# Kernel tuning notes

Measured on AMD Instinct MI355X. Metric: run time of the kernel, lower is better.

The kernel has to match this reference:

```python
"""Hybrid diffusion / flow-matching backbone: 2 trunk layers over latent tokens with a context prefix.

Inputs:
  x     (BATCH, SEQ, D_MODEL)     noisy latent tokens, flattened grid (row = t // GRID_W, col = t % GRID_W)
  c     (BATCH, D_MODEL)          per-sample conditioning (timestep + pooled condition)
  ctx   (BATCH, CTX_LEN, D_MODEL) context tokens (un-noised prefix through the same trunk)
  c_ctx (D_MODEL,)                learned constant modulation vector for context tokens
Output:
  (BATCH, SEQ, D_MODEL) latent stream after DEPTH layers.

Even layers: GQA attention (QK RMS-norm, 2-D axial rotary) || chunked spatial-gating MLP, one combined
input projection, SiLU gate path, one output projection. Odd layers: grouped 2-D Fourier mixing with SiLU
gate path. Every layer: adaLN shift/scale/gate, DeepNorm post-LayerNorm residual.
"""
import jax, jax.numpy as jnp
from jax import lax

D_MODEL = 1024
BATCH = 16
SEQ = 2048
DEPTH = 2

CTX_LEN = 256
GRID_W = 64
EXPAND = 2
D_INNER = EXPAND * D_MODEL
HEAD_DIM = 128
A_WIDTH = D_INNER // 2
N_Q_HEADS = A_WIDTH // HEAD_DIM
N_KV_HEADS = 2
Q_PER_KV = N_Q_HEADS // N_KV_HEADS
KV_WIDTH = N_KV_HEADS * HEAD_DIM
B_WIDTH = D_INNER - A_WIDTH
CHUNK = 128
B_GROUP_DIM = 128
B_GROUPS = B_WIDTH // B_GROUP_DIM
C_GROUP_DIM = 128
C_GROUPS = D_INNER // C_GROUP_DIM
Q_BLOCK = 128
ROPE_THETA = 10000.0
EVEN_SPLITS = (A_WIDTH, A_WIDTH + KV_WIDTH, A_WIDTH + 2 * KV_WIDTH,
               A_WIDTH + 2 * KV_WIDTH + B_WIDTH, A_WIDTH + 2 * KV_WIDTH + 2 * B_WIDTH)
EVEN_IN = A_WIDTH + 2 * KV_WIDTH + 2 * B_WIDTH + D_INNER
ODD_IN = 2 * D_INNER
N_EVEN = (DEPTH + 1) // 2
N_ODD = DEPTH // 2
ALPHA = (2 * DEPTH) ** 0.25
BETA = (8 * DEPTH) ** -0.25
EPS = 1e-6
MOD_INIT = 0.5


def layer_norm(x, g=None, b=None):
    x32 = x.astype(jnp.float32)
    mu = jnp.mean(x32, axis=-1, keepdims=True)
    var = jnp.mean(jnp.square(x32 - mu), axis=-1, keepdims=True)
    y = (x32 - mu) * lax.rsqrt(var + EPS)
    if g is not None:
        y = y * g.astype(jnp.float32) + b.astype(jnp.float32)
    return y.astype(x.dtype)


def rms_norm(x, g):
    x32 = x.astype(jnp.float32)
    y = x32 * lax.rsqrt(jnp.mean(jnp.square(x32), axis=-1, keepdims=True) + EPS)
    return (y * g.astype(jnp.float32)).astype(x.dtype)


def adaln(cond, w_mod, b_mod):
    h = jax.nn.silu(cond) @ w_mod + b_mod
    return jnp.split(h, 3, axis=-1)


def modulate(x, shift, scale):
    return layer_norm(x) * (1.0 + scale) + shift


def axial_rope_tables(n_tokens, dtype):
    rows = n_tokens // GRID_W
    r, cl = jnp.meshgrid(jnp.arange(rows), jnp.arange(GRID_W), indexing="ij")
    row = r.reshape(-1).astype(jnp.float32)
    col = cl.reshape(-1).astype(jnp.float32)
    n_pairs_axis = HEAD_DIM // 4
    inv_freq = ROPE_THETA ** (-jnp.arange(n_pairs_axis, dtype=jnp.float32) / n_pairs_axis)
    ang = jnp.concatenate([row[:, None] * inv_freq, col[:, None] * inv_freq], axis=-1)
    return jnp.cos(ang).astype(dtype), jnp.sin(ang).astype(dtype)


def apply_rope(x, cos, sin):
    half = HEAD_DIM // 2
    x1, x2 = x[..., :half], x[..., half:]
    cs, sn = cos[:, None, :], sin[:, None, :]
    return jnp.concatenate([x1 * cs - x2 * sn, x2 * cs + x1 * sn], axis=-1)


def attend_blocked(q, k, v):
    bsz, t = q.shape[0], q.shape[1]
    nblk = t // Q_BLOCK
    qb = q.reshape(bsz, nblk, Q_BLOCK, N_KV_HEADS, Q_PER_KV, HEAD_DIM).transpose(1, 0, 2, 3, 4, 5)
    scale = HEAD_DIM ** -0.5

    def one_block(qblk):
        s = jnp.einsum("bqkgd,bskd->bkgqs", qblk, k).astype(jnp.float32) * scale
        p = jax.nn.softmax(s, axis=-1).astype(v.dtype)
        return jnp.einsum("bkgqs,bskd->bqkgd", p, v)

    o = lax.map(one_block, qb)
    return o.transpose(1, 0, 2, 3, 4, 5).reshape(bsz, t, N_Q_HEADS * HEAD_DIM)


def chunk_spatial_gate(u, v, ln_g, ln_b, w_s, b_s):
    bsz, t = v.shape[0], v.shape[1]
    vn = layer_norm(v, ln_g, ln_b).reshape(bsz, t // CHUNK, CHUNK, B_GROUPS, B_GROUP_DIM)
    mixed = jnp.einsum("gpq,bnqgc->bnpgc", w_s, vn) + b_s.T[:, :, None]
    return u * mixed.reshape(bsz, t, B_WIDTH)


def fourier_mix(h):
    bsz, t, w = h.shape
    hg = h.astype(jnp.float32).reshape(bsz, t, C_GROUPS, C_GROUP_DIM)
    f = jnp.fft.fft2(hg, axes=(1, 3), norm="ortho").real
    return f.reshape(bsz, t, w).astype(h.dtype)


def even_project(h, w_in, q_g, k_g):
    bsz, t = h.shape[0], h.shape[1]
    z = h @ w_in
    q, k, v, bu, bv, g = jnp.split(z, EVEN_SPLITS, axis=-1)
    q = rms_norm(q.reshape(bsz, t, N_Q_HEADS, HEAD_DIM), q_g)
    k = rms_norm(k.reshape(bsz, t, N_KV_HEADS, HEAD_DIM), k_g)
    v = v.reshape(bsz, t, N_KV_HEADS, HEAD_DIM)
    return q, k, v, jax.nn.gelu(bu), jax.nn.gelu(bv), g


def even_layer(x, ctx, c, c_ctx, w_mod, b_mod, post_g, post_b, w_in, q_g, k_g,
               v_ln_g, v_ln_b, w_s, b_s, w_out, cos, sin, update_ctx):
    sh, sc, gt = adaln(c, w_mod, b_mod)
    sh_c, sc_c, gt_c = adaln(c_ctx, w_mod, b_mod)
    m = modulate(x, sh[:, None], sc[:, None])
    mc = modulate(ctx, sh_c, sc_c)
    q, k, v, bu, bv, g = even_project(m, w_in, q_g, k_g)
    qc, kc, vc, buc, bvc, gc = even_project(mc, w_in, q_g, k_g)
    q = apply_rope(q, cos, sin)
    k = apply_rope(k, cos, sin)
    a = attend_blocked(q, jnp.concatenate([kc, k], axis=1), jnp.concatenate([vc, v], axis=1))
    s = chunk_spatial_gate(bu, bv, v_ln_g, v_ln_b, w_s, b_s)
    y = (jnp.concatenate([a, s], axis=-1) * jax.nn.silu(g)) @ w_out
    x_new = layer_norm(ALPHA * x + gt[:, None] * y, post_g, post_b)
    if update_ctx:
        ac = attend_blocked(qc, kc, vc)
        scx = chunk_spatial_gate(buc, bvc, v_ln_g, v_ln_b, w_s, b_s)
        yc = (jnp.concatenate([ac, scx], axis=-1) * jax.nn.silu(gc)) @ w_out
        ctx = layer_norm(ALPHA * ctx + gt_c * yc, post_g, post_b)
    return x_new, ctx


def odd_stream(h_in, shift, scale, gate, w_in, w_out, post_g, post_b):
    m = modulate(h_in, shift, scale)
    hb, g = jnp.split(m @ w_in, 2, axis=-1)
    y = (fourier_mix(hb) * jax.nn.silu(g)) @ w_out
    return layer_norm(ALPHA * h_in + gate * y, post_g, post_b)


def odd_layer(x, ctx, c, c_ctx, w_mod, b_mod, post_g, post_b, w_in, w_out, update_ctx):
    sh, sc, gt = adaln(c, w_mod, b_mod)
    x_new = odd_stream(x, sh[:, None], sc[:, None], gt[:, None], w_in, w_out, post_g, post_b)
    if update_ctx:
        sh_c, sc_c, gt_c = adaln(c_ctx, w_mod, b_mod)
        ctx = odd_stream(ctx, sh_c, sc_c, gt_c, w_in, w_out, post_g, post_b)
    return x_new, ctx


def setup_inputs(seed: int = 0) -> dict:
    key = jax.random.key(seed)
    ks = jax.random.split(key, 20)
    f32 = jnp.float32
    nrm = lambda k, shape, s: jax.random.normal(k, shape, f32) * s
    return {
        "x": nrm(ks[0], (BATCH, SEQ, D_MODEL), 1.0),
        "c": nrm(ks[1], (BATCH, D_MODEL), 1.0),
        "ctx": nrm(ks[2], (BATCH, CTX_LEN, D_MODEL), 1.0),
        "c_ctx": nrm(ks[3], (D_MODEL,), 1.0),
        "w_mod": nrm(ks[4], (DEPTH, D_MODEL, 3 * D_MODEL), MOD_INIT * D_MODEL ** -0.5),
        "b_mod": nrm(ks[5], (DEPTH, 3 * D_MODEL), 0.01),
        "post_ln_g": 1.0 + nrm(ks[6], (DEPTH, D_MODEL), 0.01),
        "post_ln_b": nrm(ks[7], (DEPTH, D_MODEL), 0.01),
        "even_w_in": nrm(ks[8], (N_EVEN, D_MODEL, EVEN_IN), D_MODEL ** -0.5),
        "even_q_norm": 1.0 + nrm(ks[9], (N_EVEN, HEAD_DIM), 0.01),
        "even_k_norm": 1.0 + nrm(ks[10], (N_EVEN, HEAD_DIM), 0.01),
        "even_v_ln_g": 1.0 + nrm(ks[11], (N_EVEN, B_WIDTH), 0.01),
        "even_v_ln_b": nrm(ks[12], (N_EVEN, B_WIDTH), 0.01),
        "even_w_s": nrm(ks[13], (N_EVEN, B_GROUPS, CHUNK, CHUNK), CHUNK ** -0.5),
        "even_b_s": 1.0 + nrm(ks[14], (N_EVEN, B_GROUPS, CHUNK), 0.01),
        "even_w_out": nrm(ks[15], (N_EVEN, D_INNER, D_MODEL), BETA * D_INNER ** -0.5),
        "odd_w_in": nrm(ks[16], (N_ODD, D_MODEL, ODD_IN), D_MODEL ** -0.5),
        "odd_w_out": nrm(ks[17], (N_ODD, D_INNER, D_MODEL), BETA * D_INNER ** -0.5),
    }


def reference(x, c, ctx, c_ctx, w_mod, b_mod, post_ln_g, post_ln_b, even_w_in, even_q_norm,
              even_k_norm, even_v_ln_g, even_v_ln_b, even_w_s, even_b_s, even_w_out,
              odd_w_in, odd_w_out):
    cos, sin = axial_rope_tables(x.shape[1], x.dtype)
    for l in range(DEPTH):
        update_ctx = l < DEPTH - 1
        i = l // 2
        if l % 2 == 0:
            x, ctx = even_layer(x, ctx, c, c_ctx, w_mod[l], b_mod[l], post_ln_g[l], post_ln_b[l],
                                even_w_in[i], even_q_norm[i], even_k_norm[i], even_v_ln_g[i],
                                even_v_ln_b[i], even_w_s[i], even_b_s[i], even_w_out[i],
                                cos, sin, update_ctx)
        else:
            x, ctx = odd_layer(x, ctx, c, c_ctx, w_mod[l], b_mod[l], post_ln_g[l], post_ln_b[l],
                               odd_w_in[i], odd_w_out[i], update_ctx)
    return x
```

## Files before the change

### kernel.hip

```cpp
#include <hip/hip_runtime.h>
#include <hip/hip_cooperative_groups.h>
#include <cstdio>
#include <cstdint>
namespace cg = cooperative_groups;

typedef unsigned short bf16_t;
using bf16x8 = __attribute__((ext_vector_type(8))) short;
using s16x4  = __attribute__((ext_vector_type(4))) short;
using f32x16 = __attribute__((ext_vector_type(16))) float;
using u32x4  = __attribute__((ext_vector_type(4))) unsigned;
using u32x2  = __attribute__((ext_vector_type(2))) unsigned;

constexpr int DM = 1024, NB = 16, SEQ = 2048, CTXL = 256, SKV = SEQ + CTXL;
constexpr int NTOK = NB * SEQ;
constexpr int NCTX = NB * CTXL;
constexpr int EVEN_IN = 5632, ODD_IN = 4096, DIN = 2048;
constexpr float ALPHA = 1.4142135623730951f;
constexpr float EPS = 1e-6f;

constexpr size_t MiB = 1ull << 20;
constexpr size_t OFF_WT_EIN = 0, OFF_WT_EOUT = 11 * MiB, OFF_WT_OIN = 15 * MiB, OFF_WT_OOUT = 23 * MiB;
constexpr size_t OFF_TAB_C = 27 * MiB, OFF_TAB_S = 30 * MiB, OFF_SMALL = 33 * MiB;
constexpr size_t OFF_CDM = OFF_SMALL, OFF_CDP = OFF_SMALL + 64 * 1024, OFF_WSB = OFF_SMALL + 128 * 1024;
constexpr size_t OFF_ROPE = OFF_SMALL + 384 * 1024, OFF_MOD = OFF_SMALL + 512 * 1024, OFF_XM = OFF_SMALL + 1024 * 1024;
// ... 203 lines not shown
          acc[mi][nj][4 * q + 2], acc[mi][nj][4 * q + 3]);
}

template <class F>
__device__ __forceinline__ void epi_foreach(const f32x16 (&acc)[2][2], F&& f) {
  const int tid = tid_fresh(), wid = tid >> 6, lane = tid & 63, r32 = lane & 31, hi = lane >> 5, wm = wid >> 1, wn = wid & 1;
#pragma unroll
  for (int mi = 0; mi < 2; ++mi)
#pragma unroll
    for (int nj = 0; nj < 2; ++nj)
#pragma unroll
      for (int q = 0; q < 4; ++q)
        f(wm * 64 + mi * 32 + r32, nj * 64 + wn * 32 + q * 8 + hi * 4, acc[mi][nj][4 * q + 0], acc[mi][nj][4 * q + 1],
          acc[mi][nj][4 * q + 2], acc[mi][nj][4 * q + 3]);
}
__device__ __forceinline__ void st_bf4(bf16_t* p, float a, float b, float c, float d) {
  u32x2 w = {cvtpk(a, b), cvtpk(c, d)}; *(u32x2*)p = w;
}

__device__ __forceinline__ void tr_tile(const float* src, bf16_t* dst, int K, int N, int kt, int nt, float* tile) {
  const int tid = tid_fresh(), k0 = kt * 64, n0 = nt * 64;
#pragma unroll
  for (int j = 0; j < 8; ++j) { const int e = j * 512 + tid, r = e >> 6, c = e & 63; tile[r * 65 + c] = src[(size_t)(k0 + r) * N + n0 + c]; }
  __syncthreads();
  const int rn = tid >> 3, ck = (tid & 7) * 8;
  const float v0 = tile[(ck + 0) * 65 + rn], v1 = tile[(ck + 1) * 65 + rn], v2 = tile[(ck + 2) * 65 + rn], v3 = tile[(ck + 3) * 65 + rn];
  const float v4 = tile[(ck + 4) * 65 + rn], v5 = tile[(ck + 5) * 65 + rn], v6 = tile[(ck + 6) * 65 + rn], v7 = tile[(ck + 7) * 65 + rn];
  u32x4 w = {cvtpk(v0, v1), cvtpk(v2, v3), cvtpk(v4, v5), cvtpk(v6, v7)};
  *(u32x4*)(dst + (size_t)(n0 + rn) * K + k0 + ck) = w;
  __syncthreads();
}

__device__ __forceinline__ void phase0(const Params& p, char* smem) {
  const int tid = tid_fresh(), G = gridDim.x, bid = blockIdx.x;
  char* ws = p.ws;
  {
    float* s = (float*)smem;
    float* part = (float*)(smem + 17 * 1024 * 4);
    float* MOD = (float*)(ws + OFF_MOD);
    for (int u = bid; u < 96; u += G) {
      const int l = u / 48, j0 = (u % 48) * 64;
      for (int e = tid; e < 17 * 1024; e += 512) { const int r = e >> 10, k = e & 1023; const float cv = (r < 16) ? p.c[r * 1024 + k] : p.c_ctx[k]; s[e] = silu_f(cv); }
      __syncthreads();
      const int col = tid & 63, ks = tid >> 6;
      float a0 = 0, a1 = 0, a2 = 0, a3 = 0, a4 = 0, a5 = 0, a6 = 0, a7 = 0, a8 = 0, a9 = 0, a10 = 0, a11 = 0, a12 = 0, a13 = 0, a14 = 0, a15 = 0, a16 = 0;
      const float* w = p.w_mod + (size_t)l * 1024 * 3072 + j0 + col;
#pragma unroll 4
      for (int k = ks * 128; k < ks * 128 + 128; ++k) {
        const float wv = w[(size_t)k * 3072];
        a0 += s[0 * 1024 + k] * wv; a1 += s[1 * 1024 + k] * wv; a2 += s[2 * 1024 + k] * wv; a3 += s[3 * 1024 + k] * wv;
        a4 += s[4 * 1024 + k] * wv; a5 += s[5 * 1024 + k] * wv; a6 += s[6 * 1024 + k] * wv; a7 += s[7 * 1024 + k] * wv;
        a8 += s[8 * 1024 + k] * wv; a9 += s[9 * 1024 + k] * wv; a10 += s[10 * 1024 + k] * wv; a11 += s[11 * 1024 + k] * wv;
        a12 += s[12 * 1024 + k] * wv; a13 += s[13 * 1024 + k] * wv; a14 += s[14 * 1024 + k] * wv; a15 += s[15 * 1024 + k] * wv;
        a16 += s[16 * 1024 + k] * wv;
      }
      float* pp = part + ks * 17 * 64 + col;
      pp[0 * 64] = a0; pp[1 * 64] = a1; pp[2 * 64] = a2; pp[3 * 64] = a3; pp[4 * 64] = a4; pp[5 * 64] = a5; pp[6 * 64] = a6; pp[7 * 64] = a7;
      pp[8 * 64] = a8; pp[9 * 64] = a9; pp[10 * 64] = a10; pp[11 * 64] = a11; pp[12 * 64] = a12; pp[13 * 64] = a13; pp[14 * 64] = a14; pp[15 * 64] = a15;
      pp[16 * 64] = a16;
      __syncthreads();
      for (int e = tid; e < 17 * 64; e += 512) {
        const int r = e >> 6, cc = e & 63;
        float t = p.b_mod[l * 3072 + j0 + cc];
#pragma unroll
        for (int q = 0; q < 8; ++q) t += part[q * 17 * 64 + r * 64 + cc];
        MOD[(size_t)(l * 17 + r) * 3072 + j0 + cc] = t;
      }
      __syncthreads();
    }
  }
  {
    float* tile = (float*)smem;
    constexpr int T0 = 16 * 88, T1 = 32 * 16, T2 = 16 * 64, T3 = 32 * 16;
    for (int u = bid; u < T0 + T1 + T2 + T3; u += G) {
      if (u < T0) tr_tile(p.e_w_in, (bf16_t*)(ws + OFF_WT_EIN), 1024, EVEN_IN, u / 88, u % 88, tile);
      else if (u < T0 + T1) { const int v = u - T0; tr_tile(p.e_w_out, (bf16_t*)(ws + OFF_WT_EOUT), 2048, 1024, v / 16, v % 16, tile); }
      else if (u < T0 + T1 + T2) { const int v = u - T0 - T1; tr_tile(p.o_w_in, (bf16_t*)(ws + OFF_WT_OIN), 1024, ODD_IN, v / 64, v % 64, tile); }
      else { const int v = u - T0 - T1 - T2; tr_tile(p.o_w_out, (bf16_t*)(ws + OFF_WT_OOUT), 2048, 1024, v / 16, v % 16, tile); }
    }
  }
  {
    const long gt = (long)bid * 512 + tid, gn = (long)G * 512;
    bf16_t* TC = (bf16_t*)(ws + OFF_TAB_C); bf16_t* TS = (bf16_t*)(ws + OFF_TAB_S);
    for (long e = gt; e < 1280L * 1024; e += gn) {
      const int tp = (int)(e >> 10), t = (int)(e & 1023);
      float v = 0.f;
      if (tp <= 1024) { const int m = (tp * t) & 2047; v = cospif((float)m * (1.f / 1024.f)); }
      TC[e] = f2bf(v);
    }
    for (long e = gt; e < 1024L * 1024; e += gn) {
      const int tp = (int)(e >> 10), t = (int)(e & 1023);
      const int m = (tp * t) & 2047;
      TS[e] = f2bf(sinpif((float)m * (1.f / 1024.f)));
    }
    bf16_t* CDM = (bf16_t*)(ws + OFF_CDM); bf16_t* CDP = (bf16_t*)(ws + OFF_CDP);
    for (long e = gt; e < 128L * 256; e += gn) {
      const int cp = (int)(e >> 8), k = (int)(e & 255);
      const int m = (cp * (k & 127)) & 127;
      const float x = (float)m * (1.f / 64.f);
      float vm, vp;
      if (k < 128) { vm = cospif(x); vp = vm; } else { vp = sinpif(x); vm = -vp; }
      CDM[e] = f2bf(vm); CDP[e] = f2bf(vp);
    }
    bf16_t* WSB = (bf16_t*)(ws + OFF_WSB);
    for (long e = gt; e < 8L * 128 * 128; e += gn) WSB[e] = f2bf(p.e_ws[e]);
    float2* ROPE = (float2*)(ws + OFF_ROPE);
    for (long e = gt; e < 64L * 32; e += gn) {
      const int pos = (int)(e >> 5), i = (int)(e & 31);
      const float inv = powf(10000.f, -(float)i / 32.f);
      const float ang = (float)pos * inv;
      ROPE[e] = make_float2(cosf(ang), sinf(ang));
    }
  }
}

__device__ __forceinline__ void ln_rows_modulate(const float* src, bf16_t* dst, int nrows, int rows_per_b, const float* mod17, int fixed_row) {
  const int tid = tid_fresh(), wid = tid >> 6, lane = tid & 63;
  const int gw = blockIdx.x * 8 + wid, nw = gridDim.x * 8;
  float4 n0, n1, n2, n3;
  { const int r0 = gw < nrows ? gw : 0; const float4* ps = (const float4*)(src + (size_t)r0 * 1024); n0 = ps[lane]; n1 = ps[lane + 64]; n2 = ps[lane + 128]; n3 = ps[lane + 192]; }
  for (int row = gw; row < nrows; row += nw) {
    float4 v0 = n0, v1 = n1, v2 = n2, v3 = n3;
    { const int nr = (row + nw < nrows) ? row + nw : row;
      const float4* ps = (const float4*)(src + (size_t)nr * 1024); n0 = ps[lane]; n1 = ps[lane + 64]; n2 = ps[lane + 128]; n3 = ps[lane + 192]; }
    float s = v0.x + v0.y + v0.z + v0.w + v1.x + v1.y + v1.z + v1.w + v2.x + v2.y + v2.z + v2.w + v3.x + v3.y + v3.z + v3.w;
    const float mu = wave_sum(s) * (1.f / 1024.f);
    v0.x -= mu; v0.y -= mu; v0.z -= mu; v0.w -= mu; v1.x -= mu; v1.y -= mu; v1.z -= mu; v1.w -= mu;
    v2.x -= mu; v2.y -= mu; v2.z -= mu; v2.w -= mu; v3.x -= mu; v3.y -= mu; v3.z -= mu; v3.w -= mu;
    float q = v0.x * v0.x + v0.y * v0.y + v0.z * v0.z + v0.w * v0.w + v1.x * v1.x + v1.y * v1.y + v1.z * v1.z + v1.w * v1.w +
              v2.x * v2.x + v2.y * v2.y + v2.z * v2.z + v2.w * v2.w + v3.x * v3.x + v3.y * v3.y + v3.z * v3.z + v3.w * v3.w;
    const float rstd = rsqrtf(wave_sum(q) * (1.f / 1024.f) + EPS);
    const int mr = (fixed_row >= 0) ? fixed_row : (row / rows_per_b);
    const float* md = mod17 + (size_t)mr * 3072;
    bf16_t* pd = dst + (size_t)row * 1024;
#define MODST(V, J) { const int col = (lane + 64 * J) * 4; const float4 sh = *(const float4*)(md + col); const float4 sc = *(const float4*)(md + 1024 + col); \
      st_bf4(pd + col, V.x * rstd * (1.f + sc.x) + sh.x, V.y * rstd * (1.f + sc.y) + sh.y, V.z * rstd * (1.f + sc.z) + sh.z, V.w * rstd * (1.f + sc.w) + sh.w); }
    MODST(v0, 0) MODST(v1, 1) MODST(v2, 2) MODST(v3, 3)
#undef MODST
  }
}

__device__ __forceinline__ void phase2(const Params& p, char* smem) {
  char* ws = p.ws;
  const bf16_t* M0 = (const bf16_t*)(ws + OFF_M0); const bf16_t* MC = (const bf16_t*)(ws + OFF_MC);
  const bf16_t* WT = (const bf16_t*)(ws + OFF_WT_EIN);
  bf16_t* Q = (bf16_t*)(ws + OFF_Q); bf16_t* KA = (bf16_t*)(ws + OFF_KALL); bf16_t* VA = (bf16_t*)(ws + OFF_VALL);
  bf16_t* BU = (bf16_t*)(ws + OFF_BU); bf16_t* BV = (bf16_t*)(ws + OFF_BV); bf16_t* SG = (bf16_t*)(ws + OFF_SG);
  const float2* ROPE = (const float2*)(ws + OFF_ROPE);
  const int tid = tid_fresh(), wid = tid >> 6, lane = tid & 63, r32 = lane & 31, hi = lane >> 5, wm = wid >> 1, wn = wid & 1;
  const int lb = logical_block();
  for (int u = lb; u < 2816 + 32; u += gridDim.x) {
    const bool isctx = (u >= 2816);
    int mt, nt;
    if (!isctx) { mt = u / 22; nt = u % 22; } else { const int v = u - 2816; mt = v >> 1; nt = 4 + (v & 1); }
    const bf16_t* A = (isctx ? MC : M0) + (size_t)mt * 256 * 1024;
    f32x16 acc[2][4];
    gemm2(mkPlain(A, 1024), mkPlain(WT + (size_t)nt * 256 * 1024, 1024), 16, smem, acc);
    if (nt < 5) {
      const bool isq = nt < 4;
      const int head = isq ? (nt * 2 + wn) : wn;
      const float* gv = isq ? p.e_qn : p.e_kn;
#pragma unroll
      for (int mi = 0; mi < 2; ++mi) {
        float ss = 0.f;
#pragma unroll
        for (int nj = 0; nj < 4; ++nj)
#pragma unroll
          for (int r = 0; r < 16; ++r) ss += acc[mi][nj][r] * acc[mi][nj][r];
        ss += __shfl_xor(ss, 32);
        const float rstd = rsqrtf(ss * (1.f / 128.f) + EPS);
        const int row = wm * 64 + mi * 32 + r32;
        int t = 0; size_t obase;
        if (!isctx) {
          const int b = mt >> 3; t = (mt & 7) * 256 + row;
          if (isq) obase = ((size_t)(b * SEQ + t) * 8 + head) * 128;
          else obase = ((size_t)(b * SKV + CTXL + t) * 2 + head) * 128;
// ... 422 lines not shown
  const int lb = logical_block();
  volatile LAS unsigned* xst = (volatile LAS unsigned*)(smem + LDS_RED + 2048);
  if (tid_fresh() < 4) xst[tid_fresh()] = 0u;
  __syncthreads();
  XcdBarrier xbar = xcd_barrier_post((unsigned*)(ws + OFF_XBAR), xst);
  if (PLO < PHI) grid.sync();

  if (PLO <= 0 && 0 <= PHI) {
  phase0(p, smem);
  }
  if (PLO <= 0 && 0 < PHI) { GSYNC(); }
  if (PLO <= 1 && 1 <= PHI) {

  ln_rows_modulate(p.x, (bf16_t*)(ws + OFF_M0), NTOK, SEQ, MOD, -1);
  ln_rows_modulate(p.ctx, (bf16_t*)(ws + OFF_MC), NCTX, CTXL, MOD, 16);
  }
  if (PLO <= 1 && 1 < PHI) { GSYNC(); }
  if (PLO <= 2 && 2 <= PHI) {

  phase2(p, smem);
  }
  if (PLO <= 2 && 2 < PHI) { GSYNC(); }
  if (PLO <= 3 && 3 <= PHI) {

  for (int u = lb; u < 1024; u += gridDim.x) {
      const int grp = u >> 5, j = u & 31, b = grp >> 1, kvh = grp & 1, hq = kvh * 4 + (j >> 3), qb = j & 7;
      const bf16_t* Qb = (const bf16_t*)(ws + OFF_Q) + ((size_t)(b * SEQ + qb * 256) * 8 + hq) * 128;
      const bf16_t* Kh = (const bf16_t*)(ws + OFF_KALL) + ((size_t)b * SKV * 2 + kvh) * 128;
      const bf16_t* Vh = (const bf16_t*)(ws + OFF_VALL) + ((size_t)b * SKV * 2 + kvh) * 128;
      bf16_t* GO = (bf16_t*)(ws + OFF_SG) + (size_t)(b * SEQ + qb * 256) * 2048 + hq * 128;
      att::attn_body(Qb, Kh, Vh, GO, SKV, smem);
  }
  for (int v = lb; v < 256; v += gridDim.x) chunk_gate_unit(p, v >> 4, v & 15, smem);
  }
  if (PLO <= 3 && 3 < PHI) { GSYNC(); }
  if (PLO <= 4 && 4 <= PHI) {

  out_proj((const bf16_t*)(ws + OFF_SG), (const bf16_t*)(ws + OFF_WT_EOUT), MOD, (bf16_t*)(ws + OFF_YG), smem);
  }
  if (PLO <= 4 && 4 < PHI) { GSYNC(); }
  if (PLO <= 5 && 5 <= PHI) {

  post_ln_rows(p.x, (const bf16_t*)(ws + OFF_YG), (float*)(ws + OFF_Q), p.post_g, p.post_b, (bf16_t*)(ws + OFF_M0), MOD + 17 * 3072);
  }
  if (PLO <= 5 && 5 < PHI) { GSYNC(); }
  if (PLO <= 6 && 6 <= PHI) {

  {
    const bf16_t* M1 = (const bf16_t*)(ws + OFF_M0); const bf16_t* WT = (const bf16_t*)(ws + OFF_WT_OIN);
    bf16_t* F = (bf16_t*)(ws + OFF_F); bf16_t* RV = (bf16_t*)(ws + OFF_RV); bf16_t* XM = (bf16_t*)(ws + OFF_XM);
    bf16_t* SG1 = (bf16_t*)(ws + OFF_SG);
    for (int u = lb; u < 2048; u += gridDim.x) {
      f32x16 acc[2][4];
      if (u < 1024) {
        const int tt = u >> 3, ct = u & 7, b = tt >> 3, t0 = (tt & 7) * 256;
        gemm2(mkPlain(WT + (size_t)ct * 256 * 1024, 1024), mkPlain(M1 + (size_t)tt * 256 * 1024, 1024), 16, smem, acc);
        epi2_foreach(acc, [&](int row, int col, float a, float bq, float c, float d) {
          const int ch = ct * 256 + row, t = t0 + col;
          const size_t base = ((size_t)b * 2048 + ch) * 1024;
          if (t < 1024) {
            st_bf4(F + base + t, a, bq, c, d);
            if (t == 0) RV[base] = 0;
          } else if (t == 1024) {
            XM[(size_t)b * 2048 + ch] = f2bf(a);
            RV[base + 1023] = f2bf(bq); RV[base + 1022] = f2bf(c); RV[base + 1021] = f2bf(d);
          } else {
            RV[base + 2048 - t] = f2bf(a); RV[base + 2047 - t] = f2bf(bq); RV[base + 2046 - t] = f2bf(c); RV[base + 2045 - t] = f2bf(d);
          }
        });
      } else {
        const int v = u - 1024, mt = v >> 3, nt = v & 7;
        gemm2(mkPlain(M1 + (size_t)mt * 256 * 1024, 1024), mkPlain(WT + (size_t)(2048 + nt * 256) * 1024, 1024), 16, smem, acc);
        epi2_foreach(acc, [&](int row, int col, float a, float bq, float c, float d) {
          st_bf4(SG1 + (size_t)(mt * 256 + row) * 2048 + nt * 256 + col, silu_f(a), silu_f(bq), silu_f(c), silu_f(d));
        });
      }
    }
  }
  }
  if (PLO <= 6 && 6 < PHI) { GSYNC(); }
  if (PLO <= 7 && 7 <= PHI) {

  {
    {
      const int tid = tid_fresh(), wid = tid >> 6, lane = tid & 63;
      const int gw = blockIdx.x * 8 + wid, nw = gridDim.x * 8;
      const bf16_t* XMr = (const bf16_t*)(ws + OFF_XM); float* PX = (float*)(ws + OFF_PX);
      u32x4 na0, na1, nb0, nb1;
      { const size_t ro = (size_t)gw * 128; const u32x4* Fr = (const u32x4*)(ws + OFF_F) + ro; const u32x4* Rr = (const u32x4*)(ws + OFF_RV) + ro;
        na0 = Fr[lane]; na1 = Fr[lane + 64]; nb0 = Rr[lane]; nb1 = Rr[lane + 64]; }
      for (int row = gw; row < 16 * 2048; row += nw) {
        const u32x4 a0 = na0, a1 = na1, b0 = nb0, b1 = nb1;
        { const int nr = (row + nw < 16 * 2048) ? row + nw : row; const size_t ro = (size_t)nr * 128;
          const u32x4* Fr = (const u32x4*)(ws + OFF_F) + ro; const u32x4* Rr = (const u32x4*)(ws + OFF_RV) + ro;
          na0 = Fr[lane]; na1 = Fr[lane + 64]; nb0 = Rr[lane]; nb1 = Rr[lane + 64]; }
        u32x4 e0, e1, o0, o1; float alt = 0.f;
#pragma unroll
        for (int k = 0; k < 4; ++k) {
          { const float al = bf_lo(a0[k]), ah = bf_hi(a0[k]), bl = bf_lo(b0[k]), bh = bf_hi(b0[k]);
            e0[k] = cvtpk(al + bl, ah + bh); o0[k] = cvtpk(al - bl, ah - bh); alt += (al + bl) - (ah + bh); }
          { const float al = bf_lo(a1[k]), ah = bf_hi(a1[k]), bl = bf_lo(b1[k]), bh = bf_hi(b1[k]);
            e1[k] = cvtpk(al + bl, ah + bh); o1[k] = cvtpk(al - bl, ah - bh); alt += (al + bl) - (ah + bh); }
        }
        u32x4* Fw = (u32x4*)(ws + OFF_F) + (size_t)row * 128; u32x4* Rw = (u32x4*)(ws + OFF_RV) + (size_t)row * 128;
        Fw[lane] = e0; Fw[lane + 64] = e1; Rw[lane] = o0; Rw[lane + 64] = o1;
        alt = wave_sum(alt);
        if (lane == 0) PX[row] = alt + bf2f(XMr[row]);
      }
    }
    if (PLO < PHI) { GSYNC(); }
    const bf16_t* F = (const bf16_t*)(ws + OFF_F); const bf16_t* RV = (const bf16_t*)(ws + OFF_RV); const bf16_t* XM = (const bf16_t*)(ws + OFF_XM);
    const bf16_t* TC = (const bf16_t*)(ws + OFF_TAB_C); const bf16_t* TS = (const bf16_t*)(ws + OFF_TAB_S);
    bf16_t* PC = (bf16_t*)p.out; bf16_t* PS = (bf16_t*)(ws + OFF_M0);
    for (int u = lb; u < 1024; u += gridDim.x) {
      f32x16 acc[2][4];
      const int v = u & 511, b = v >> 5, mt = (v & 31) >> 3, nt = v & 7;
      const size_t bo = ((size_t)b * 2048 + nt * 256) * 1024;
      if (u < 512) {
        gemm2(mkPlain(TC + (size_t)mt * 256 * 1024, 1024), mkPlain(F + bo, 1024), 16, smem, acc);
        epi2_foreach(acc, [&](int row, int col, float a, float bq, float c, float d) {
          const int tp = mt * 256 + row, ch = nt * 256 + col;
          const u32x2 xm = *(const u32x2*)(XM + (size_t)b * 2048 + ch);
          const float sg = (tp & 1) ? -1.f : 1.f;
          a += sg * bf_lo(xm[0]); bq += sg * bf_hi(xm[0]); c += sg * bf_lo(xm[1]); d += sg * bf_hi(xm[1]);
          st_bf4(PC + ((size_t)b * 1024 + tp) * 2048 + ch, a, bq, c, d);
        });
      } else {
        gemm2(mkPlain(TS + (size_t)mt * 256 * 1024, 1024), mkPlain(RV + bo, 1024), 16, smem, acc);
        epi2_foreach(acc, [&](int row, int col, float a, float bq, float c, float d) {
          st_bf4(PS + ((size_t)b * 1024 + mt * 256 + row) * 2048 + nt * 256 + col, a, bq, c, d);
        });
      }
    }
  }
  }
  if (PLO <= 7 && 7 < PHI) { GSYNC(); }
  if (PLO <= 8 && 8 <= PHI) {

  {
    const bf16_t* PC = (const bf16_t*)p.out; const bf16_t* PS = (const bf16_t*)(ws + OFF_M0);
    const bf16_t* CDP = (const bf16_t*)(ws + OFF_CDP);
    bf16_t* SG1 = (bf16_t*)(ws + OFF_SG);
    const int tid = tid_fresh(), wid = tid >> 6, lane = tid & 63, r32 = lane & 31, hi = lane >> 5, wm = wid >> 1, wn = wid & 1;
    constexpr int TBS = 528;
    constexpr int TB_BYTES = 128 * TBS;
    char* sT = smem; char* sA = smem + TB_BYTES;
#pragma unroll
    for (int i = 0; i < 8; ++i) {
      const int id = tid + 512 * i, row = id >> 5, ck = id & 31;
      *(u32x4*)(sT + row * TBS + ck * 16) = *(const u32x4*)(CDP + row * 256 + ck * 8);
    }
    const int st_off = (tid >> 3) * LDS_ROWB + (tid & 7) * 16;
    const int a_rd = (wm * 64 + r32) * LDS_ROWB + hi * 16;
    const int b_rd = (wn * 32 + r32) * TBS + hi * 16;
    const size_t rowoff = (size_t)(tid >> 3) * 2048 + (tid & 7) * 8;
    u32x4 r00, r01, r02, r03, r10, r11, r12, r13, r20, r21, r22, r23, r30, r31, r32_, r33;
    auto a_base = [&](int u_, int s_) -> const bf16_t* {
      const int b_ = u_ >> 6, j_ = (u_ >> 4) & 3, G_ = u_ & 15;
      return ((s_ < 2) ? PC : PS) + ((size_t)b_ * 1024 + j_ * 256) * 2048 + G_ * 128 + (s_ & 1) * 64 + rowoff;
    };
#define P8_LOAD(S, U, A, B, C, D) do { const bf16_t* q_ = a_base((U), (S)); A = *(const u32x4*)(q_); B = *(const u32x4*)(q_ + (size_t)64 * 2048); \
      C = *(const u32x4*)(q_ + (size_t)128 * 2048); D = *(const u32x4*)(q_ + (size_t)192 * 2048); } while (0)
#define P8_WRITE(ST, A, B, C, D) do { char* s_ = sA + (ST) * L2_A + st_off; *(u32x4*)(s_) = A; *(u32x4*)(s_ + 64 * LDS_ROWB) = B; \
      *(u32x4*)(s_ + 128 * LDS_ROWB) = C; *(u32x4*)(s_ + 192 * LDS_ROWB) = D; } while (0)
#define P8_COMPUTE(ST, S, ACC) do { const char* sb_ = sA + (ST) * L2_A;                                              \
      _Pragma("unroll") for (int kk = 0; kk < 4; ++kk) {                                                               \
        const bf16x8 fa0 = *(const bf16x8*)(sb_ + a_rd + kk * 32);                                                      \
        const bf16x8 fa1 = *(const bf16x8*)(sb_ + a_rd + 32 * LDS_ROWB + kk * 32);                                      \
        const bf16x8 fb0 = *(const bf16x8*)(sT + b_rd + ((S) * 64 + kk * 16) * 2);                                      \
        const bf16x8 fb1 = *(const bf16x8*)(sT + b_rd + 64 * TBS + ((S) * 64 + kk * 16) * 2);                           \
        ACC[0][0] = __builtin_amdgcn_mfma_f32_32x32x16_bf16(fb0, fa0, ACC[0][0], 0, 0, 0);                              \
        ACC[0][1] = __builtin_amdgcn_mfma_f32_32x32x16_bf16(fb1, fa0, ACC[0][1], 0, 0, 0);                              \
        ACC[1][0] = __builtin_amdgcn_mfma_f32_32x32x16_bf16(fb0, fa1, ACC[1][0], 0, 0, 0);                              \
        ACC[1][1] = __builtin_amdgcn_mfma_f32_32x32x16_bf16(fb1, fa1, ACC[1][1], 0, 0, 0);                              \
      } } while (0)
    P8_LOAD(0, lb, r00, r01, r02, r03); P8_LOAD(1, lb, r10, r11, r12, r13); P8_LOAD(2, lb, r20, r21, r22, r23); P8_LOAD(3, lb, r30, r31, r32_, r33);
    for (int u = lb; u < 1024; u += gridDim.x) {
      const int un = (u + (int)gridDim.x < 1024) ? u + (int)gridDim.x : u;
      f32x16 acc1[2][2], acc2[2][2];
#pragma unroll
      for (int mi = 0; mi < 2; ++mi)
#pragma unroll
        for (int nj = 0; nj < 2; ++nj)
#pragma unroll
          for (int r = 0; r < 16; ++r) { acc1[mi][nj][r] = 0.f; acc2[mi][nj][r] = 0.f; }
      P8_WRITE(0, r00, r01, r02, r03); __syncthreads(); P8_LOAD(0, un, r00, r01, r02, r03); P8_COMPUTE(0, 0, acc1);
      P8_WRITE(1, r10, r11, r12, r13); __syncthreads(); P8_LOAD(1, un, r10, r11, r12, r13); P8_COMPUTE(1, 1, acc1);
      P8_WRITE(0, r20, r21, r22, r23); __syncthreads(); P8_LOAD(2, un, r20, r21, r22, r23); P8_COMPUTE(0, 2, acc2);
      P8_WRITE(1, r30, r31, r32_, r33); __syncthreads(); P8_LOAD(3, un, r30, r31, r32_, r33); P8_COMPUTE(1, 3, acc2);
      const int b = u >> 6, j = (u >> 4) & 3, G = u & 15;
      const float sc = 1.f / 512.f;
#pragma unroll
      for (int mi = 0; mi < 2; ++mi) {
        const int tp = j * 256 + wm * 64 + mi * 32 + r32;
#pragma unroll
        for (int nj = 0; nj < 2; ++nj)
#pragma unroll
          for (int q = 0; q < 4; ++q) {
            const int col = G * 128 + nj * 64 + wn * 32 + q * 8 + hi * 4;
            const float p0 = acc1[mi][nj][4 * q + 0], p1 = acc1[mi][nj][4 * q + 1], p2 = acc1[mi][nj][4 * q + 2], p3 = acc1[mi][nj][4 * q + 3];
            const float m0 = acc2[mi][nj][4 * q + 0], m1 = acc2[mi][nj][4 * q + 1], m2 = acc2[mi][nj][4 * q + 2], m3 = acc2[mi][nj][4 * q + 3];
            { bf16_t* gp = SG1 + ((size_t)b * 2048 + tp) * 2048 + col; const u32x2 sg = *(const u32x2*)gp;
              st_bf4(gp, (p0 - m0) * sc * bf_lo(sg[0]), (p1 - m1) * sc * bf_hi(sg[0]), (p2 - m2) * sc * bf_lo(sg[1]), (p3 - m3) * sc * bf_hi(sg[1])); }
            if (tp >= 1) { bf16_t* gp = SG1 + ((size_t)b * 2048 + (2048 - tp)) * 2048 + col; const u32x2 sg = *(const u32x2*)gp;
              st_bf4(gp, (p0 + m0) * sc * bf_lo(sg[0]), (p1 + m1) * sc * bf_hi(sg[0]), (p2 + m2) * sc * bf_lo(sg[1]), (p3 + m3) * sc * bf_hi(sg[1])); }
          }
      }
    }
#undef P8_LOAD
#undef P8_WRITE
#undef P8_COMPUTE
    {
      const float* PX = (const float*)(ws + OFF_PX);
      for (int i = blockIdx.x; i < 256; i += gridDim.x) {
        if (tid < 128) {
          const int b = i >> 4, G = i & 15;
          const float* px = PX + (size_t)b * 2048 + G * 128;
          float y = 0.f;
          for (int c = 0; c < 128; ++c) y += px[c] * bf2f(*(const bf16_t*)(sT + tid * TBS + c * 2));
          bf16_t* gp = SG1 + ((size_t)b * 2048 + 1024) * 2048 + G * 128 + tid;
          *gp = f2bf(y * (1.f / 512.f) * bf2f(*gp));
        }
      }
// ... 55 lines not shown
```

Before: 2.277 ms.

## Split Fourier DFT stage into even/odd half-size transforms via extra folding

Applies another radix-2 style decomposition to the sequence-axis DFT in the odd layer. The pre-pass now folds the data a second time into four half-length streams (EE, EO, OE, OO), each multiplied by a 512x512 cos/sin table instead of 1024-length tables, which halves the GEMM K dimension. Boundary terms are handled in the epilogue using saved scalars. The cost is more scratch buffers, cross-lane shuffles in the pre-pass, and more intricate epilogue bookkeeping.

```diff
diff --git a/kernel.hip b/kernel.hip
--- a/kernel.hip
+++ b/kernel.hip
@@ -309,16 +309,15 @@
   {
     const long gt = (long)bid * 512 + tid, gn = (long)G * 512;
     bf16_t* TC = (bf16_t*)(ws + OFF_TAB_C); bf16_t* TS = (bf16_t*)(ws + OFF_TAB_S);
-    for (long e = gt; e < 1280L * 1024; e += gn) {
-      const int tp = (int)(e >> 10), t = (int)(e & 1023);
-      float v = 0.f;
-      if (tp <= 1024) { const int m = (tp * t) & 2047; v = cospif((float)m * (1.f / 1024.f)); }
+    (void)TS;
+    for (long e = gt; e < 4L * 512 * 512; e += gn) {
+      const int ty = (int)(e >> 18), sidx = (int)((e >> 9) & 511), t = (int)(e & 511);
+      float v;
+      if (ty == 0) v = cospif((float)((sidx * t) & 1023) * (1.f / 512.f));
+      else if (ty == 1) v = cospif((float)(((2 * sidx + 1) * t) & 2047) * (1.f / 1024.f));
+      else if (ty == 2) v = sinpif((float)((sidx * t) & 1023) * (1.f / 512.f));
+      else v = sinpif((float)(((2 * sidx + 1) * t) & 2047) * (1.f / 1024.f));
       TC[e] = f2bf(v);
-    }
-    for (long e = gt; e < 1024L * 1024; e += gn) {
-      const int tp = (int)(e >> 10), t = (int)(e & 1023);
-      const int m = (tp * t) & 2047;
-      TS[e] = f2bf(sinpif((float)m * (1.f / 1024.f)));
     }
     bf16_t* CDM = (bf16_t*)(ws + OFF_CDM); bf16_t* CDP = (bf16_t*)(ws + OFF_CDP);
     for (long e = gt; e < 128L * 256; e += gn) {
@@ -907,55 +906,80 @@
   if (PLO <= 7 && 7 <= PHI) {
 
   {
+    bf16_t* EE = (bf16_t*)p.out + (size_t)32 * MiB;
+    bf16_t* EO = EE + (size_t)16 * MiB;
+    bf16_t* OE = (bf16_t*)(ws + OFF_M0); bf16_t* OO = OE + (size_t)16 * MiB;
+    float* PX = (float*)(ws + OFF_PX); float* E512 = PX + 32768; float* O512 = PX + 65536;
     {
       const int tid = tid_fresh(), wid = tid >> 6, lane = tid & 63;
       const int gw = blockIdx.x * 8 + wid, nw = gridDim.x * 8;
-      const bf16_t* XMr = (const bf16_t*)(ws + OFF_XM); float* PX = (float*)(ws + OFF_PX);
+      const bf16_t* XMr = (const bf16_t*)(ws + OFF_XM);
       u32x4 na0, na1, nb0, nb1;
       { const size_t ro = (size_t)gw * 128; const u32x4* Fr = (const u32x4*)(ws + OFF_F) + ro; const u32x4* Rr = (const u32x4*)(ws + OFF_RV) + ro;
         na0 = Fr[lane]; na1 = Fr[lane + 64]; nb0 = Rr[lane]; nb1 = Rr[lane + 64]; }
+      const int src1 = 63 - lane, src0 = (64 - lane) & 63;
       for (int row = gw; row < 16 * 2048; row += nw) {
         const u32x4 a0 = na0, a1 = na1, b0 = nb0, b1 = nb1;
         { const int nr = (row + nw < 16 * 2048) ? row + nw : row; const size_t ro = (size_t)nr * 128;
           const u32x4* Fr = (const u32x4*)(ws + OFF_F) + ro; const u32x4* Rr = (const u32x4*)(ws + OFF_RV) + ro;
           na0 = Fr[lane]; na1 = Fr[lane + 64]; nb0 = Rr[lane]; nb1 = Rr[lane + 64]; }
-        u32x4 e0, e1, o0, o1; float alt = 0.f;
+        float e1[8], o1[8], e2[8], o2[8];
 #pragma unroll
         for (int k = 0; k < 4; ++k) {
           { const float al = bf_lo(a0[k]), ah = bf_hi(a0[k]), bl = bf_lo(b0[k]), bh = bf_hi(b0[k]);
-            e0[k] = cvtpk(al + bl, ah + bh); o0[k] = cvtpk(al - bl, ah - bh); alt += (al + bl) - (ah + bh); }
+            e1[2 * k] = al + bl; e1[2 * k + 1] = ah + bh; o1[2 * k] = al - bl; o1[2 * k + 1] = ah - bh; }
           { const float al = bf_lo(a1[k]), ah = bf_hi(a1[k]), bl = bf_lo(b1[k]), bh = bf_hi(b1[k]);
-            e1[k] = cvtpk(al + bl, ah + bh); o1[k] = cvtpk(al - bl, ah - bh); alt += (al + bl) - (ah + bh); }
+            e2[2 * k] = al + bl; e2[2 * k + 1] = ah + bh; o2[2 * k] = al - bl; o2[2 * k + 1] = ah - bh; }
         }
-        u32x4* Fw = (u32x4*)(ws + OFF_F) + (size_t)row * 128; u32x4* Rw = (u32x4*)(ws + OFF_RV) + (size_t)row * 128;
-        Fw[lane] = e0; Fw[lane + 64] = e1; Rw[lane] = o0; Rw[lane + 64] = o1;
+        float alt = 0.f;
+#pragma unroll
+        for (int j = 0; j < 8; j += 2) alt += (e1[j] - e1[j + 1]) + (e2[j] - e2[j + 1]);
+        float me[8], mo[8];
+        me[0] = __shfl(e2[0], src0); mo[0] = __shfl(o2[0], src0);
+        if (lane == 0) { me[0] = 0.f; mo[0] = 0.f; }
+#pragma unroll
+        for (int j = 1; j < 8; ++j) { me[j] = __shfl(e2[8 - j], src1); mo[j] = __shfl(o2[8 - j], src1); }
+        u32x4 wee, weo, woe, woo;
+#pragma unroll
+        for (int k = 0; k < 4; ++k) {
+          wee[k] = cvtpk(e1[2 * k] + me[2 * k], e1[2 * k + 1] + me[2 * k + 1]);
+          weo[k] = cvtpk(e1[2 * k] - me[2 * k], e1[2 * k + 1] - me[2 * k + 1]);
+          woe[k] = cvtpk(o1[2 * k] - mo[2 * k], o1[2 * k + 1] - mo[2 * k + 1]);
+          woo[k] = cvtpk(o1[2 * k] + mo[2 * k], o1[2 * k + 1] + mo[2 * k + 1]);
+        }
+        const size_t wo = (size_t)row * 64 + lane;
+        ((u32x4*)EE)[wo] = wee; ((u32x4*)EO)[wo] = weo; ((u32x4*)OE)[wo] = woe; ((u32x4*)OO)[wo] = woo;
         alt = wave_sum(alt);
-        if (lane == 0) PX[row] = alt + bf2f(XMr[row]);
+        if (lane == 0) { PX[row] = alt + bf2f(XMr[row]); E512[row] = e2[0]; O512[row] = o2[0]; }
       }
     }
     if (PLO < PHI) { GSYNC(); }
-    const bf16_t* F = (const bf16_t*)(ws + OFF_F); const bf16_t* RV = (const bf16_t*)(ws + OFF_RV); const bf16_t* XM = (const bf16_t*)(ws + OFF_XM);
-    const bf16_t* TC = (const bf16_t*)(ws + OFF_TAB_C); const bf16_t* TS = (const bf16_t*)(ws + OFF_TAB_S);
-    bf16_t* PC = (bf16_t*)p.out; bf16_t* PS = (bf16_t*)(ws + OFF_M0);
+    const bf16_t* XM = (const bf16_t*)(ws + OFF_XM);
+    const bf16_t* TAB = (const bf16_t*)(ws + OFF_TAB_C);
+    bf16_t* PC = (bf16_t*)p.out; bf16_t* PS = (bf16_t*)(ws + OFF_F);
     for (int u = lb; u < 1024; u += gridDim.x) {
       f32x16 acc[2][4];
-      const int v = u & 511, b = v >> 5, mt = (v & 31) >> 3, nt = v & 7;
-      const size_t bo = ((size_t)b * 2048 + nt * 256) * 1024;
-      if (u < 512) {
-        gemm2(mkPlain(TC + (size_t)mt * 256 * 1024, 1024), mkPlain(F + bo, 1024), 16, smem, acc);
-        epi2_foreach(acc, [&](int row, int col, float a, float bq, float c, float d) {
-          const int tp = mt * 256 + row, ch = nt * 256 + col;
-          const u32x2 xm = *(const u32x2*)(XM + (size_t)b * 2048 + ch);
-          const float sg = (tp & 1) ? -1.f : 1.f;
-          a += sg * bf_lo(xm[0]); bq += sg * bf_hi(xm[0]); c += sg * bf_lo(xm[1]); d += sg * bf_hi(xm[1]);
-          st_bf4(PC + ((size_t)b * 1024 + tp) * 2048 + ch, a, bq, c, d);
-        });
-      } else {
-        gemm2(mkPlain(TS + (size_t)mt * 256 * 1024, 1024), mkPlain(RV + bo, 1024), 16, smem, acc);
-        epi2_foreach(acc, [&](int row, int col, float a, float bq, float c, float d) {
-          st_bf4(PS + ((size_t)b * 1024 + mt * 256 + row) * 2048 + nt * 256 + col, a, bq, c, d);
-        });
-      }
+      const int ty = u >> 8, v = u & 255, b = v >> 4, mt = (v >> 3) & 1, nt = v & 7;
+      const bf16_t* Bsrc = (ty == 0) ? EE : (ty == 1) ? EO : (ty == 2) ? OE : OO;
+      gemm2(mkPlain(TAB + (size_t)ty * 512 * 512 + (size_t)mt * 256 * 512, 512), mkPlain(Bsrc + ((size_t)b * 2048 + nt * 256) * 512, 512), 8, smem, acc);
+      bf16_t* dstP = (ty < 2) ? PC : PS;
+      const int par = ty & 1;
+      epi2_foreach(acc, [&](int row, int col, float a, float bq, float c, float d) {
+        const int sidx = mt * 256 + row, tp = 2 * sidx + par, ch = nt * 256 + col;
+        const size_t vi = (size_t)b * 2048 + ch;
+        const float sg = (sidx & 1) ? -1.f : 1.f;
+        if (ty == 0) {
+          const u32x2 xm = *(const u32x2*)(XM + vi); const float4 em = *(const float4*)(E512 + vi);
+          a += sg * em.x + bf_lo(xm[0]); bq += sg * em.y + bf_hi(xm[0]); c += sg * em.z + bf_lo(xm[1]); d += sg * em.w + bf_hi(xm[1]);
+        } else if (ty == 1) {
+          const u32x2 xm = *(const u32x2*)(XM + vi);
+          a -= bf_lo(xm[0]); bq -= bf_hi(xm[0]); c -= bf_lo(xm[1]); d -= bf_hi(xm[1]);
+        } else if (ty == 3) {
+          const float4 om = *(const float4*)(O512 + vi);
+          a += sg * om.x; bq += sg * om.y; c += sg * om.z; d += sg * om.w;
+        }
+        st_bf4(dstP + ((size_t)b * 1024 + tp) * 2048 + ch, a, bq, c, d);
+      });
     }
   }
   }
@@ -963,7 +987,7 @@
   if (PLO <= 8 && 8 <= PHI) {
 
   {
-    const bf16_t* PC = (const bf16_t*)p.out; const bf16_t* PS = (const bf16_t*)(ws + OFF_M0);
+    const bf16_t* PC = (const bf16_t*)p.out; const bf16_t* PS = (const bf16_t*)(ws + OFF_F);
     const bf16_t* CDP = (const bf16_t*)(ws + OFF_CDP);
     bf16_t* SG1 = (bf16_t*)(ws + OFF_SG);
     const int tid = tid_fresh(), wid = tid >> 6, lane = tid & 63, r32 = lane & 31, hi = lane >> 5, wm = wid >> 1, wn = wid & 1;
```

After: 2.255 ms. No clear change (-0.9%).
